# Performance work log

Hardware: AMD Instinct MI355X
Metric: run time of the kernel (lower is better)

The kernel has to match this reference:

```python
import math
import jax, jax.numpy as jnp
from jax import lax

D_MODEL = 1024
BATCH = 2
SEQ = 8192
DEPTH = 2

CHUNK = 64
Q_BLOCK = 128
ROPE_THETA = 500000.0
EPS = 1e-6

GLA_HEADS = 4
GLA_KEY_DIM = D_MODEL // 2
GLA_VAL_DIM = D_MODEL
GLA_DK = GLA_KEY_DIM // GLA_HEADS
GLA_DV = GLA_VAL_DIM // GLA_HEADS
GLA_LOW_RANK = 16
GLA_GATE_NORMALIZER = 16.0

SSM_D_INNER = 2 * D_MODEL
SSM_HEAD_DIM = 64
SSM_HEADS = SSM_D_INNER // SSM_HEAD_DIM
SSM_GROUPS = 4
SSM_HEADS_PER_GROUP = SSM_HEADS // SSM_GROUPS
SSM_STATE = 128
SSM_CONV_W = 4
SSM_BC_WIDTH = SSM_GROUPS * SSM_STATE
SSM_CONV_DIM = SSM_D_INNER + 2 * SSM_BC_WIDTH

DIFF_HEADS = 8
DIFF_HEAD_DIM = 64
DIFF_V_DIM = 2 * DIFF_HEAD_DIM
DIFF_QK_WIDTH = DIFF_HEADS * 2 * DIFF_HEAD_DIM
DIFF_V_WIDTH = DIFF_HEADS * DIFF_V_DIM
ROT_DIM = DIFF_HEAD_DIM // 4
DIFF_SUBLN_EPS = 1e-5

N_BRANCHES = 3
D_FF = 4 * D_MODEL

IN_SPLITS = (GLA_KEY_DIM, GLA_KEY_DIM, GLA_VAL_DIM, GLA_LOW_RANK, GLA_VAL_DIM,
             SSM_D_INNER, SSM_CONV_DIM, SSM_HEADS,
             DIFF_QK_WIDTH, DIFF_QK_WIDTH, DIFF_V_WIDTH,
             N_BRANCHES * D_MODEL)
IN_COLS = (GLA_KEY_DIM + GLA_KEY_DIM + GLA_VAL_DIM + GLA_LOW_RANK + GLA_VAL_DIM
           + SSM_D_INNER + SSM_CONV_DIM + SSM_HEADS
           + DIFF_QK_WIDTH + DIFF_QK_WIDTH + DIFF_V_WIDTH + N_BRANCHES * D_MODEL)


F32 = jnp.float32


def _rms(x, eps=EPS):
    xf = x.astype(F32)
    return xf * lax.rsqrt(jnp.mean(xf * xf, axis=-1, keepdims=True) + eps)


def rmsnorm(x, g):
    return (_rms(x) * g.astype(F32)).astype(x.dtype)


def _split_points():
    pts = []
    acc = 0
    for s in IN_SPLITS[:-1]:
        acc += s
        pts.append(acc)
    return pts


def segsum(t):
    T = t.shape[-1]
    tr = jnp.broadcast_to(t[..., :, None], t.shape + (T,))
    strict = jnp.tril(jnp.ones((T, T), bool), -1)
    cs = jnp.cumsum(jnp.where(strict, tr, 0.0), axis=-2)
    return jnp.where(jnp.tril(jnp.ones((T, T), bool)), cs, -jnp.inf)


def gla_mixer(q, k, v, gk_low, g_out, w_gk2, b_gk, norm_g):
    bsz, s_len, _ = q.shape
    nc = s_len // CHUNK
    gk = jax.nn.log_sigmoid(gk_low.astype(F32) @ w_gk2.astype(F32) + b_gk.astype(F32)) / GLA_GATE_NORMALIZER

    def to_chunks(t, d):
        return t.astype(F32).reshape(bsz, nc, CHUNK, GLA_HEADS, d).transpose(1, 0, 3, 2, 4)

    qc = to_chunks(q, GLA_DK) * (GLA_DK ** -0.5)
    kc = to_chunks(k, GLA_DK)
    vc = to_chunks(v, GLA_DV)
    bc = jnp.cumsum(to_chunks(gk, GLA_DK), axis=-2)
    causal = jnp.tril(jnp.ones((CHUNK, CHUNK), bool))

    def step(state, inp):
        qi, ki, vi, bi = inp
        o_inter = jnp.einsum('bhcd,bhde->bhce', qi * jnp.exp(bi), state)
        rel = bi[:, :, :, None, :] - bi[:, :, None, :, :]
        decay = jnp.exp(jnp.where(causal[:, :, None], rel, -jnp.inf))
        scores = jnp.einsum('bhid,bhjd,bhijd->bhij', qi, ki, decay)
        o = o_inter + jnp.einsum('bhij,bhje->bhie', scores, vi)
        b_last = bi[:, :, -1:, :]
        state = state * jnp.exp(b_last)[:, :, 0, :, None] + jnp.einsum(
            'bhcd,bhce->bhde', ki * jnp.exp(b_last - bi), vi)
        return state, o

    s0 = jnp.zeros((bsz, GLA_HEADS, GLA_DK, GLA_DV), F32)
    _, o = lax.scan(step, s0, (qc, kc, vc, bc))
    o = o.transpose(1, 0, 3, 2, 4).reshape(bsz, s_len, GLA_HEADS, GLA_DV)
    g = g_out.astype(F32).reshape(bsz, s_len, GLA_HEADS, GLA_DV)
    o = _rms(o) * norm_g.astype(F32) * jax.nn.silu(g)
    return o.reshape(bsz, s_len, GLA_VAL_DIM).astype(q.dtype)


def ssd_mixer(z, xbc, dt_raw, conv_w, conv_b, dt_bias, a_log, d_skip, norm_g):
    bsz, s_len, _ = z.shape
    nc = s_len // CHUNK
    G, R, P, N = SSM_GROUPS, SSM_HEADS_PER_GROUP, SSM_HEAD_DIM, SSM_STATE
    xp = jnp.pad(xbc.astype(F32), ((0, 0), (SSM_CONV_W - 1, 0), (0, 0)))
    conv = conv_b.astype(F32)
    for i in range(SSM_CONV_W):
        conv = conv + xp[:, i:i + s_len, :] * conv_w[i].astype(F32)
    xbc = jax.nn.silu(conv)
    xs = xbc[..., :SSM_D_INNER]
    bm = xbc[..., SSM_D_INNER:SSM_D_INNER + SSM_BC_WIDTH]
    cm = xbc[..., SSM_D_INNER + SSM_BC_WIDTH:]
    dt = jax.nn.softplus(dt_raw.astype(F32) + dt_bias.astype(F32))
    a = -jnp.exp(a_log.astype(F32))

    x_c = xs.reshape(bsz, nc, CHUNK, G, R, P)
    dtc = dt.reshape(bsz, nc, CHUNK, G, R)
    xdt = x_c * dtc[..., None]
    bc = bm.reshape(bsz, nc, CHUNK, G, N)
    cc = cm.reshape(bsz, nc, CHUNK, G, N)
    da = (dtc * a.reshape(G, R)).transpose(0, 3, 4, 1, 2)
    a_cum = jnp.cumsum(da, axis=-1)

    lmat = jnp.exp(segsum(da))
    y_diag = jnp.einsum('bclgn,bcsgn,bgrcls,bcsgrp->bclgrp', cc, bc, lmat, xdt)
    decay_states = jnp.exp(a_cum[..., -1:] - a_cum)
    states = jnp.einsum('bclgn,bgrcl,bclgrp->bcgrpn', bc, decay_states, xdt)
    states = jnp.concatenate([jnp.zeros_like(states[:, :1]), states], axis=1)
    chunk_decay = jnp.exp(segsum(jnp.pad(a_cum[..., -1], ((0, 0), (0, 0), (0, 0), (1, 0)))))
    states = jnp.einsum('bgrzc,bcgrpn->bzgrpn', chunk_decay, states)[:, :-1]
    y_off = jnp.einsum('bclgn,bcgrpn,bgrcl->bclgrp', cc, states, jnp.exp(a_cum))
    y = y_diag + y_off + x_c * d_skip.astype(F32).reshape(G, R)[:, :, None]
    y = y.reshape(bsz, s_len, SSM_D_INNER) * jax.nn.silu(z.astype(F32))
    y = _rms(y.reshape(bsz, s_len, G, SSM_D_INNER // G)).reshape(bsz, s_len, SSM_D_INNER)
    return (y * norm_g.astype(F32)).astype(z.dtype)


def partial_rope(t, cos, sin):
    half = ROT_DIM // 2
    t1 = t[..., :half]
    t2 = t[..., half:ROT_DIM]
    return jnp.concatenate([t1 * cos - t2 * sin, t2 * cos + t1 * sin, t[..., ROT_DIM:]], axis=-1)


def diff_mixer(q, k, v, positions, lq1, lk1, lq2, lk2, norm_g, lambda_init):
    bsz, s_len, _ = q.shape
    nb = s_len // Q_BLOCK
    q = q.astype(F32).reshape(bsz, s_len, DIFF_HEADS, 2, DIFF_HEAD_DIM)
    k = k.astype(F32).reshape(bsz, s_len, DIFF_HEADS, 2, DIFF_HEAD_DIM)
    v = v.astype(F32).reshape(bsz, s_len, DIFF_HEADS, DIFF_V_DIM)
    inv_freq = ROPE_THETA ** (-jnp.arange(0, ROT_DIM, 2, dtype=F32) / ROT_DIM)
    ang = positions.astype(F32)[..., None] * inv_freq
    cos = jnp.cos(ang)[:, :, None, None, :]
    sin = jnp.sin(ang)[:, :, None, None, :]
    q = partial_rope(q, cos, sin)
    k = partial_rope(k, cos, sin)
    lam = (jnp.exp(jnp.sum(lq1.astype(F32) * lk1.astype(F32)))
           - jnp.exp(jnp.sum(lq2.astype(F32) * lk2.astype(F32))) + lambda_init)

    qb = q.reshape(bsz, nb, Q_BLOCK, DIFF_HEADS, 2, DIFF_HEAD_DIM).transpose(1, 0, 3, 4, 2, 5)
    kt = k.transpose(0, 2, 3, 1, 4)
    vt = v.transpose(0, 2, 1, 3)
    key_chunk = jnp.arange(s_len) // CHUNK
    scale = DIFF_HEAD_DIM ** -0.5

    def attend(args):
        q_blk, blk = args
        q_chunk = (blk * Q_BLOCK + jnp.arange(Q_BLOCK)) // CHUNK
        allowed = key_chunk[None, :] <= q_chunk[:, None]
        s = jnp.einsum('bhtqd,bhtkd->bhtqk', q_blk, kt) * scale
        p = jax.nn.softmax(jnp.where(allowed, s, -jnp.inf), axis=-1)
        w = p[:, :, 0] - lam * p[:, :, 1]
        return jnp.einsum('bhqk,bhkd->bhqd', w, vt)

    o = lax.map(attend, (qb, jnp.arange(nb)))
    o = o.transpose(1, 0, 3, 2, 4).reshape(bsz, s_len, DIFF_HEADS, DIFF_V_DIM)
    o = _rms(o, DIFF_SUBLN_EPS) * norm_g.astype(F32) * (1.0 - lambda_init)
    return o.reshape(bsz, s_len, DIFF_V_WIDTH).astype(positions.dtype if False else jnp.result_type(norm_g))


def setup_inputs(seed: int = 0) -> dict:
    key = jax.random.key(seed)
    ks = jax.random.split(key, 32)

    def nrm(k, shape, scale):
        return jax.random.normal(k, shape, F32) * scale

    x = jax.random.normal(ks[0], (BATCH, SEQ, D_MODEL), F32)
    offset = jax.random.randint(ks[1], (BATCH,), 0, 4096, dtype=jnp.int32)
    positions = offset[:, None] + jnp.arange(SEQ, dtype=jnp.int32)[None, :]
    dt = jnp.exp(jax.random.uniform(ks[10], (DEPTH, SSM_HEADS), F32, math.log(1e-3), math.log(1e-1)))
    return {
        'x': x,
        'positions': positions,
        'norm_mix_g': 1.0 + nrm(ks[2], (DEPTH, D_MODEL), 0.01),
        'w_in': nrm(ks[3], (DEPTH, D_MODEL, IN_COLS), D_MODEL ** -0.5),
        'b_gate': nrm(ks[4], (DEPTH, N_BRANCHES * D_MODEL), 0.01),
        'gla_w_gk2': nrm(ks[5], (DEPTH, GLA_LOW_RANK, GLA_KEY_DIM), GLA_LOW_RANK ** -0.5),
        'gla_b_gk': nrm(ks[6], (DEPTH, GLA_KEY_DIM), 0.01),
        'gla_norm_g': 1.0 + nrm(ks[7], (DEPTH, GLA_DV), 0.01),
        'ssm_conv_w': nrm(ks[8], (DEPTH, SSM_CONV_W, SSM_CONV_DIM), SSM_CONV_W ** -0.5),
        'ssm_conv_b': nrm(ks[9], (DEPTH, SSM_CONV_DIM), 0.01),
        'ssm_dt_bias': dt + jnp.log(-jnp.expm1(-dt)),
        'ssm_a_log': jnp.log(jax.random.uniform(ks[11], (DEPTH, SSM_HEADS), F32, 1.0, 16.0)),
        'ssm_d': 1.0 + nrm(ks[12], (DEPTH, SSM_HEADS), 0.01),
        'ssm_norm_g': 1.0 + nrm(ks[13], (DEPTH, SSM_D_INNER), 0.01),
        'diff_lq1': nrm(ks[14], (DEPTH, DIFF_HEAD_DIM), 0.1),
        'diff_lk1': nrm(ks[15], (DEPTH, DIFF_HEAD_DIM), 0.1),
        'diff_lq2': nrm(ks[16], (DEPTH, DIFF_HEAD_DIM), 0.1),
        'diff_lk2': nrm(ks[17], (DEPTH, DIFF_HEAD_DIM), 0.1),
        'diff_norm_g': 1.0 + nrm(ks[18], (DEPTH, DIFF_V_DIM), 0.01),
        'w_br_gla': nrm(ks[19], (DEPTH, GLA_VAL_DIM, D_MODEL), GLA_VAL_DIM ** -0.5),
        'w_br_ssm': nrm(ks[20], (DEPTH, SSM_D_INNER, D_MODEL), SSM_D_INNER ** -0.5),
        'w_br_diff': nrm(ks[21], (DEPTH, DIFF_V_WIDTH, D_MODEL), DIFF_V_WIDTH ** -0.5),
        'w_out': nrm(ks[22], (DEPTH, D_MODEL, D_MODEL), D_MODEL ** -0.5),
        'norm_mlp_g': 1.0 + nrm(ks[23], (DEPTH, D_MODEL), 0.01),
        'w_mlp_up': nrm(ks[24], (DEPTH, D_MODEL, D_FF), D_MODEL ** -0.5),
        'w_mlp_down': nrm(ks[25], (DEPTH, D_FF, D_MODEL), D_FF ** -0.5),
        'norm_final_g': 1.0 + nrm(ks[26], (D_MODEL,), 0.01),
    }


# ... rest of the reference not shown
```

## Files before the change

kernel.hip:

```cpp
#include <hip/hip_runtime.h>
#include <hip/hip_cooperative_groups.h>
#include <cstdio>
#include <cstdint>
namespace cg = cooperative_groups;

#define LAS __attribute__((address_space(3)))
#define DI __device__ __forceinline__
typedef unsigned short bf16_t;
typedef short bf16x8 __attribute__((ext_vector_type(8)));
typedef short s16x4 __attribute__((ext_vector_type(4)));
typedef float f32x4 __attribute__((ext_vector_type(4)));
typedef float f32x16 __attribute__((ext_vector_type(16)));
typedef unsigned u32x4 __attribute__((ext_vector_type(4)));
typedef unsigned u32x2 __attribute__((ext_vector_type(2)));
typedef float f32x2_t __attribute__((ext_vector_type(2)));
typedef __bf16 bf16x2_t __attribute__((ext_vector_type(2)));

DI unsigned pk2(float lo, float hi) { f32x2_t v = {lo, hi}; bf16x2_t b = __builtin_convertvector(v, bf16x2_t); return __builtin_bit_cast(unsigned, b); }
DI bf16_t f2bf(float f) { return (bf16_t)(pk2(f, 0.f) & 0xffffu); }
DI float bf2f(unsigned b) { return __uint_as_float(b << 16); }
DI float bflo(unsigned w) { return __uint_as_float(w << 16); }
DI float bfhi(unsigned w) { return __uint_as_float(w & 0xffff0000u); }
DI f32x4 mfma16(bf16x8 a, bf16x8 b, f32x4 c) { return __builtin_amdgcn_mfma_f32_16x16x32_bf16(a, b, c, 0, 0, 0); }
DI f32x16 mfma32(bf16x8 a, bf16x8 b, f32x16 c) { return __builtin_amdgcn_mfma_f32_32x32x16_bf16(a, b, c, 0, 0, 0); }
// ... 434 lines not shown
#pragma unroll
            for (int nb = 0; nb < 2; ++nb) *(f32x4*)(states + ((size_t)(w * 16 + mb * 2 + nb) * 64 + lane) * 4) = S[mb][nb];
        if (tid < 128) ((float*)(ws + WS_DECG))[un * 128 + tid] = dtot;
    }
}
DI void gla_scan(const Params& p) {
    const int gid = blockIdx.x * 512 + opaque_tid();
    for (int it = gid; it < 65536; it += gridDim.x * 512) {
        const int chain = it >> 13, e = it & 8191, b = chain >> 2, h = chain & 3;
        const int tile = (e >> 6) & 15, lane = e & 63, d0 = 16 * (tile >> 1) + (lane >> 4) * 4;
        f32x4* st = (f32x4*)(p.ws + WS_STG); const float* dec = (const float*)(p.ws + WS_DECG);
        f32x4 run = (f32x4){0.f, 0.f, 0.f, 0.f};
        for (int hb = 0; hb < 4; ++hb) {
            f32x4 u[8];
#pragma unroll
            for (int s = 0; s < 8; ++s) u[s] = st[(size_t)((b * 32 + hb * 8 + s) * 4 + h) * 8192 + e];
            asm volatile("" ::: "memory");
#pragma unroll
            for (int s = 0; s < 8; ++s) { const int un = (b * 32 + hb * 8 + s) * 4 + h; const f32x4 dc = *(const f32x4*)(dec + un * 128 + d0);
                st[(size_t)un * 8192 + e] = run; run = run * dc + u[s]; }
        }
    }
}

constexpr int S_ACUM = 0, S_DTV = 256, S_MISC = 512, S_XDT = 1024, S_XD2 = 10240, S_BN = 19456, S_BT = 36864, S_CN = 55296, S_GL = 72704, S_SB = 81920;
DI float softplusf_(float x) { const float e = __expf(x); return x > 20.f ? x : (x < -10.f ? e : __logf(1.f + e)); }
template <int MODE> DI void ssd_unit(const Params& p, int l, int un, LAS unsigned char* lds) {
    const int tid = opaque_tid(), lane = tid & 63, w = __builtin_amdgcn_readfirstlane(tid >> 6), r16 = lane & 15, quad = lane >> 4;
    const int sc = un >> 5, head = un & 31, g = head >> 3, tok0 = sc * 256;
    unsigned char* ws = p.ws;
    bf16_t* Zb = (bf16_t*)(ws + WS_R + (size_t)(head >> 4) * BLK) + (head & 15) * 64;
    const bf16_t* Xb = (const bf16_t*)(ws + WS_R + (size_t)(2 + (head >> 4)) * BLK) + (head & 15) * 64;
    const bf16_t* BCb = (const bf16_t*)(ws + WS_R + 4 * BLK);
    const float* small = (const float*)(ws + WS_SMALL);
    float* ssq = (float*)(ws + WS_SSQ);
    float* states = (float*)(ws + WS_STS) + (size_t)un * 8192;
    const float* cw = p.in[8] + (size_t)l * 4 * 3072; const float* cbias = p.in[9] + l * 3072;
    const float dtb = p.in[10][l * 32 + head], aneg = -__expf(p.in[11][l * 32 + head]), Dh = p.in[12][l * 32 + head];
    f32x4 st[4];
    if (MODE == 3) {
#pragma unroll
        for (int pb = 0; pb < 4; ++pb) { st[pb] = *(const f32x4*)(states + ((size_t)(w * 4 + pb) * 64 + lane) * 4);
            *(LAS u32x2*)(lds + S_SB + (16 * pb + r16) * 272 + (16 * w + quad * 4) * 2) = (u32x2){pk2(st[pb][0], st[pb][1]), pk2(st[pb][2], st[pb][3])}; }
    } else {
#pragma unroll
        for (int pb = 0; pb < 4; ++pb) st[pb] = (f32x4){0.f, 0.f, 0.f, 0.f};
    }
    const int px = tid & 63, tq = tid >> 6;
    float wx[4];
#pragma unroll
    for (int i = 0; i < 4; ++i) wx[i] = cw[i * 3072 + head * 64 + px];
    const float bx = cbias[head * 64 + px];
    float atot = 0.f;
    for (int j = 0; j < 4; ++j) {
        const int t0 = tok0 + 64 * j, s0 = t0 & (SEQ - 1);
        if (w == 0) {
            const float dt = softplusf_(small[(size_t)(t0 + lane) * 64 + 16 + head] + dtb);
            float cs = dt * aneg;
#pragma unroll
            for (int o = 1; o < 64; o <<= 1) { const float v = __shfl_up(cs, o); if (lane >= o) cs += v; }
            ((LAS float*)(lds + S_ACUM))[lane] = cs; ((LAS float*)(lds + S_DTV))[lane] = dt;
            if (lane == 63) ((LAS float*)(lds + S_MISC))[0] = cs;
        }
        __syncthreads();
        const float alast = ((const LAS float*)(lds + S_MISC))[0];
        atot += alast;
        {
            float xv[11];
#pragma unroll
            for (int k = 0; k < 11; ++k) { const int tt = tq * 8 - 3 + k; xv[k] = (s0 + tt >= 0) ? bf2f(Xb[(size_t)(t0 + tt) * 1024 + px]) : 0.f; }
            unsigned a1[4], a2[4]; float e1[2], e2[2];
#pragma unroll
            for (int i = 0; i < 8; ++i) { const int t = tq * 8 + i;
                const float cv = bx + xv[i] * wx[0] + xv[i + 1] * wx[1] + xv[i + 2] * wx[2] + xv[i + 3] * wx[3];
                const float xd = siluf_(cv) * ((const LAS float*)(lds + S_DTV))[t];
                e1[i & 1] = xd; e2[i & 1] = xd * __expf(alast - ((const LAS float*)(lds + S_ACUM))[t]);
                if (i & 1) { a1[i >> 1] = pk2(e1[0], e1[1]); a2[i >> 1] = pk2(e2[0], e2[1]); } }
            *(LAS u32x4*)(lds + S_XDT + px * 144 + tq * 16) = (u32x4){a1[0], a1[1], a1[2], a1[3]};
            *(LAS u32x4*)(lds + S_XD2 + px * 144 + tq * 16) = (u32x4){a2[0], a2[1], a2[2], a2[3]};
        }
        {
            const bf16_t* BCc = (const bf16_t*)(ws + WS_STG);
#pragma unroll
            for (int i = 0; i < 2; ++i) { const int pid = tid + 512 * i, c8 = pid >> 6, t = pid & 63;
                const u32x4 v = *(const u32x4*)(BCc + (size_t)(t0 + t) * 1024 + g * 128 + c8 * 8);
                if (MODE == 3) *(LAS u32x4*)(lds + S_BN + t * 272 + c8 * 16) = v;
                LAS bf16_t* bt = (LAS bf16_t*)(lds + S_BT) + (c8 * 8) * 72 + t;
#pragma unroll
                for (int e = 0; e < 4; ++e) { bt[(2 * e) * 72] = (bf16_t)(v[e] & 0xffffu); bt[(2 * e + 1) * 72] = (bf16_t)(v[e] >> 16); }
                if (MODE == 3) { const u32x4 cv = *(const u32x4*)(BCc + (size_t)(t0 + t) * 1024 + 512 + g * 128 + c8 * 8); *(LAS u32x4*)(lds + S_CN + t * 272 + c8 * 16) = cv; } }
        }
        __syncthreads();
        if (MODE == 3) {
            f32x4 y[2];
#pragma unroll
            for (int e = 0; e < 2; ++e) { const int x = 2 * w + e, tb = x >> 2, sb = x & 3;
                f32x4 a = (f32x4){0.f, 0.f, 0.f, 0.f};
                if (sb <= tb) a = mm16<4>(a, lds + S_BN + sb * 16 * 272, 272, lds + S_CN + tb * 16 * 272, 272, lane);
                const int t = 16 * tb + r16, sb0 = 16 * sb + quad * 4;
                const float act = ((const LAS float*)(lds + S_ACUM))[t], dtt = ((const LAS float*)(lds + S_DTV))[t];
                float v[4];
#pragma unroll
                for (int jj = 0; jj < 4; ++jj) { const int s = sb0 + jj; float val = 0.f;
                    if (s <= t) val = a[jj] * __expf(act - ((const LAS float*)(lds + S_ACUM))[s]);
                    if (s == t) val += Dh * __builtin_amdgcn_rcpf(dtt);
                    v[jj] = val; }
                *(LAS u32x2*)(lds + S_GL + t * 144 + sb0 * 2) = (u32x2){pk2(v[0], v[1]), pk2(v[2], v[3])};
                const int pb = sb;
                y[e] = mm16<4>((f32x4){0.f, 0.f, 0.f, 0.f}, lds + S_SB + pb * 16 * 272, 272, lds + S_CN + tb * 16 * 272, 272, lane);
                y[e] = y[e] * __expf(act);
            }
            __syncthreads();
#pragma unroll
            for (int e = 0; e < 2; ++e) { const int x = 2 * w + e, tb = x >> 2, pb = x & 3;
                y[e] = mm16<2>(y[e], lds + S_XDT + pb * 16 * 144, 144, lds + S_GL + tb * 16 * 144, 144, lane);
                const int t = 16 * tb + r16; bf16_t* zp = Zb + (size_t)(t0 + t) * 1024 + 16 * pb + quad * 4;
                const u32x2 zw = *(const u32x2*)zp;
                f32x4 r; r[0] = y[e][0] * siluf_(bflo(zw.x)); r[1] = y[e][1] * siluf_(bfhi(zw.x)); r[2] = y[e][2] * siluf_(bflo(zw.y)); r[3] = y[e][3] * siluf_(bfhi(zw.y));
                float ss = r[0] * r[0] + r[1] * r[1] + r[2] * r[2] + r[3] * r[3];
                ss += __shfl_xor(ss, 16); ss += __shfl_xor(ss, 32);
                if (quad == 0) atomicAdd(ssq + (size_t)(t0 + t) * 4 + g, ss);
                *(u32x2*)zp = (u32x2){pk2(r[0], r[1]), pk2(r[2], r[3])}; }
        }
        {
            const float da = __expf(alast);
#pragma unroll
            for (int pb = 0; pb < 4; ++pb) { st[pb] = st[pb] * da;
                st[pb] = mm16<2>(st[pb], lds + S_BT + w * 16 * 144, 144, lds + S_XD2 + pb * 16 * 144, 144, lane);
                if (MODE == 3) *(LAS u32x2*)(lds + S_SB + (16 * pb + r16) * 272 + (16 * w + quad * 4) * 2) = (u32x2){pk2(st[pb][0], st[pb][1]), pk2(st[pb][2], st[pb][3])}; }
        }
        __syncthreads();
    }
    if (MODE == 1) {
#pragma unroll
        for (int pb = 0; pb < 4; ++pb) *(f32x4*)(states + ((size_t)(w * 4 + pb) * 64 + lane) * 4) = st[pb];
        if (tid == 0) ((float*)(ws + WS_DECS))[un] = __expf(atot);
    }
}

DI void conv_bc(const Params& p, int l) {
    const bf16_t* BC = (const bf16_t*)(p.ws + WS_R + 4 * BLK); bf16_t* O = (bf16_t*)(p.ws + WS_STG);
    const float* cw = p.in[8] + (size_t)l * 4 * 3072 + 2048; const float* cb = p.in[9] + l * 3072 + 2048;
    const int gt = blockIdx.x * 512 + opaque_tid();
    for (int it = gt; it < 1024 * 256; it += gridDim.x * 512) {
        const int c = it & 1023, r0 = (it >> 10) * 64;
        const float w0 = cw[c], w1 = cw[3072 + c], w2 = cw[2 * 3072 + c], w3 = cw[3 * 3072 + c], b = cb[c];
        float x0 = 0.f, x1 = 0.f, x2 = 0.f;
        if ((r0 & (SEQ - 1)) != 0) { x0 = bf2f(BC[(size_t)(r0 - 3) * 1024 + c]); x1 = bf2f(BC[(size_t)(r0 - 2) * 1024 + c]); x2 = bf2f(BC[(size_t)(r0 - 1) * 1024 + c]); }
#pragma unroll 8
        for (int i = 0; i < 64; ++i) { const float x3 = bf2f(BC[(size_t)(r0 + i) * 1024 + c]); const float cv = b + x0 * w0 + x1 * w1 + x2 * w2 + x3 * w3;
            O[(size_t)(r0 + i) * 1024 + c] = f2bf(siluf_(cv)); x0 = x1; x1 = x2; x2 = x3; }
    }
}
DI void ssd_scan(const Params& p) {
    const int gid = blockIdx.x * 512 + opaque_tid();
    for (int it = gid; it < 131072; it += gridDim.x * 512) {
        const int chain = it >> 11, e = it & 2047, b = chain >> 5, head = chain & 31;
        f32x4* st = (f32x4*)(p.ws + WS_STS); const float* dec = (const float*)(p.ws + WS_DECS);
        f32x4 run = (f32x4){0.f, 0.f, 0.f, 0.f};
        for (int hb = 0; hb < 4; ++hb) {
            f32x4 u[8];
#pragma unroll
            for (int s = 0; s < 8; ++s) u[s] = st[(size_t)((b * 32 + hb * 8 + s) * 32 + head) * 2048 + e];
            asm volatile("" ::: "memory");
#pragma unroll
            for (int s = 0; s < 8; ++s) { const int un = (b * 32 + hb * 8 + s) * 32 + head; const float dc = dec[un];
                st[(size_t)un * 2048 + e] = run; run = run * dc + u[s]; }
        }
    }
}

typedef short v4i16_t __attribute__((ext_vector_type(4)));
DI s16x4 vtr(const LAS unsigned char* p) { return __builtin_bit_cast(s16x4, __builtin_amdgcn_ds_read_tr16_b64_v4i16((LAS v4i16_t*)p)); }
constexpr int A_K = 0, A_V = 34816, A_X = 0, A_Y = 65536, A_NG = 100352;
DI void attn_unit(const Params& p, int b, int h, int qb, float lam, float oscale, LAS unsigned char* lds) {
    const int tid = opaque_tid(), lane = tid & 63, w = __builtin_amdgcn_readfirstlane(tid >> 6), rg = w & 3, sub = w >> 2, q = lane & 31, hh = lane >> 5;
    bf16_t* Qd = (bf16_t*)(p.ws + WS_R + 4 * BLK); const bf16_t* Kd = (const bf16_t*)(p.ws + WS_R + 5 * BLK); const bf16_t* Vd = (const bf16_t*)(p.ws + WS_R + 6 * BLK);
    const int tok0 = b * SEQ + qb * 128;
    bf16x8 qf[4];
    { const bf16_t* qp = Qd + (size_t)(tok0 + rg * 32 + q) * 1024 + h * 128 + sub * 64 + hh * 8;
#pragma unroll
      for (int ks = 0; ks < 4; ++ks) qf[ks] = *(const bf16x8*)(qp + ks * 16); }
    const int NT = 2 * qb + 2;
    u32x4 kr[2], vr[2];
    const int prow = tid >> 4, pc16 = tid & 15;
#define ATT_LOAD(t) do { _Pragma("unroll") for (int i_ = 0; i_ < 2; ++i_) { const size_t off_ = (size_t)(b * SEQ + (t) * 64 + prow + 32 * i_) * 1024 + h * 128 + pc16 * 8; \
        kr[i_] = *(const u32x4*)(Kd + off_); vr[i_] = *(const u32x4*)(Vd + off_); } } while (0)
#define ATT_STORE(buf) do { _Pragma("unroll") for (int i_ = 0; i_ < 2; ++i_) { const int o_ = (buf) * 17408 + (prow + 32 * i_) * 272 + pc16 * 16; \
        *(LAS u32x4*)(lds + A_K + o_) = kr[i_]; *(LAS u32x4*)(lds + A_V + (buf) * 18432 + (prow + 32 * i_) * 288 + pc16 * 16) = vr[i_]; } } while (0)
    f32x16 o[4];
#pragma unroll
    for (int db = 0; db < 4; ++db)
#pragma unroll
        for (int i = 0; i < 16; ++i) o[db][i] = 0.f;
    float m_run = -1e30f, l_run = 0.f;
    const float C2 = 0.18033688011112042f;
    ATT_LOAD(0); ATT_STORE(0); ATT_LOAD(1);
    __syncthreads();
    const int i16 = lane & 15, blk = (lane >> 4) & 1;
    for (int t = 0; t < NT; ++t) {
        if (t + 1 < NT) ATT_STORE((t + 1) & 1);
        if (t + 2 < NT) ATT_LOAD(t + 2);
        if (t <= 2 * qb + (rg >> 1)) {
            const LAS unsigned char* Kb = lds + A_K + (t & 1) * 17408; const LAS unsigned char* Vb = lds + A_V + (t & 1) * 18432;
            f32x16 s0, s1;
#pragma unroll
            for (int i = 0; i < 16; ++i) { s0[i] = 0.f; s1[i] = 0.f; }
#pragma unroll
            for (int ks = 0; ks < 4; ++ks) { const LAS unsigned char* kp = Kb + q * 272 + (sub * 64 + ks * 16 + hh * 8) * 2;
                s0 = mfma32(*(const LAS bf16x8*)kp, qf[ks], s0); s1 = mfma32(*(const LAS bf16x8*)(kp + 32 * 272), qf[ks], s1); }
            float mx = fmaxf(s0[0], s1[0]);
#pragma unroll
            for (int i = 1; i < 16; ++i) mx = fmaxf(mx, fmaxf(s0[i], s1[i]));
            mx = fmaxf(mx, __shfl_xor(mx, 32));
            const float m_new = fmaxf(m_run, mx), negm = -m_new * C2;
            if (__any(m_new > m_run)) {
                const float alpha = __builtin_amdgcn_exp2f((m_run - m_new) * C2);
                l_run *= alpha;
#pragma unroll
                for (int db = 0; db < 4; ++db)
#pragma unroll
                    for (int i = 0; i < 16; ++i) o[db][i] *= alpha;
            }
            float sum = 0.f;
#pragma unroll
            for (int i = 0; i < 16; ++i) { s0[i] = __builtin_amdgcn_exp2f(fmaf(s0[i], C2, negm)); s1[i] = __builtin_amdgcn_exp2f(fmaf(s1[i], C2, negm)); sum += s0[i] + s1[i]; }
            l_run += sum; m_run = m_new;
            bf16x8 pf[2][2];
#pragma unroll
            for (int s = 0; s < 2; ++s) {
                pf[0][s] = __builtin_bit_cast(bf16x8, (u32x4){pk2(s0[8 * s], s0[8 * s + 1]), pk2(s0[8 * s + 2], s0[8 * s + 3]), pk2(s0[8 * s + 4], s0[8 * s + 5]), pk2(s0[8 * s + 6], s0[8 * s + 7])});
                pf[1][s] = __builtin_bit_cast(bf16x8, (u32x4){pk2(s1[8 * s], s1[8 * s + 1]), pk2(s1[8 * s + 2], s1[8 * s + 3]), pk2(s1[8 * s + 4], s1[8 * s + 5]), pk2(s1[8 * s + 6], s1[8 * s + 7])}); }
#pragma unroll
            for (int kb = 0; kb < 2; ++kb)
#pragma unroll
                for (int s = 0; s < 2; ++s) { const LAS unsigned char* vp = Vb + (32 * kb + 16 * s + 4 * hh + (i16 >> 2)) * 288 + blk * 32 + (i16 & 3) * 8;
#pragma unroll
                    for (int db = 0; db < 4; ++db) { const s16x4 lo = vtr(vp + db * 64), hi = vtr(vp + db * 64 + 8 * 288);
                        const bf16x8 vf = (bf16x8){lo[0], lo[1], lo[2], lo[3], hi[0], hi[1], hi[2], hi[3]};
                        o[db] = mfma32(vf, pf[kb][s], o[db]); } }
        }
        __syncthreads();
    }
#undef ATT_LOAD
#undef ATT_STORE
    const float l_tot = l_run + __shfl_xor(l_run, 32);
    LAS float* X = (LAS float*)(lds + A_X) + rg * 4096;
    if (sub == 1) { const float inv = lam / l_tot;
#pragma unroll
        for (int db = 0; db < 4; ++db)
#pragma unroll
            for (int i = 0; i < 16; ++i) X[(db * 16 + i) * 64 + lane] = o[db][i] * inv; }
    __syncthreads();
    if (sub == 0) { const float inv = 1.f / l_tot; float ss = 0.f;
#pragma unroll
        for (int db = 0; db < 4; ++db)
#pragma unroll
            for (int i = 0; i < 16; ++i) { const float v = o[db][i] * inv - X[(db * 16 + i) * 64 + lane]; o[db][i] = v; ss += v * v; }
        ss += __shfl_xor(ss, 32);
        const float rs = rsqrtf(ss * (1.f / 128.f) + 1e-5f) * oscale;
        LAS bf16_t* Y = (LAS bf16_t*)(lds + A_Y) + rg * (32 * 136);
        const LAS float* ngl = (const LAS float*)(lds + A_NG);
#pragma unroll
        for (int db = 0; db < 4; ++db)
#pragma unroll
            for (int i = 0; i < 16; ++i) { const int dv = 32 * db + crow(i, hh); Y[q * 136 + dv] = f2bf(o[db][i] * rs * ngl[dv]); }
        asm volatile("s_waitcnt lgkmcnt(0)" ::: "memory");
#pragma unroll
        for (int k = 0; k < 8; ++k) { const int piece = lane + 64 * k, row = piece >> 4, c16 = piece & 15;
            const u32x4 v = *(const LAS u32x4*)((const LAS unsigned char*)Y + row * 272 + c16 * 16);
            *(u32x4*)(Qd + (size_t)(tok0 + rg * 32 + row) * 1024 + h * 128 + c16 * 8) = v; }
    }
    __syncthreads();
}
DI void attn_phase(const Params& p, int l, LAS unsigned char* lds) {
    const int tid = opaque_tid();
    float d1 = 0.f, d2 = 0.f;
    for (int i = 0; i < 64; ++i) { d1 += p.in[14][l * 64 + i] * p.in[15][l * 64 + i]; d2 += p.in[16][l * 64 + i] * p.in[17][l * 64 + i]; }
    const float lambda_init = (l == 0) ? 0.2f : 0.35550906759096934f;
    const float lam = expf(d1) - expf(d2) + lambda_init;
    if (tid < 128) ((LAS float*)(lds + A_NG))[tid] = p.in[18][l * 128 + tid];
    __syncthreads();
    for (int i = 0; i < 4; ++i)
        for (int vc = blockIdx.x; vc < 256; vc += gridDim.x) {
            const int bh = vc >> 4, s = vc & 15; const int qb = (i == 0) ? s : (i == 1) ? 31 - s : (i == 2) ? 32 + s : 63 - s;
            attn_unit(p, bh >> 3, bh & 7, qb, lam, 1.f - lambda_init, lds);
        }
}

DI void final_norm(const Params& p) {
    const float* rowsq = (const float*)(p.ws + WS_ROWSQ) + 4 * T; const float* g = p.in[26];
    const int gt = blockIdx.x * 512 + opaque_tid();
    for (int i = gt; i < T * 256; i += gridDim.x * 512) { const int row = i >> 8, c = (i & 255) * 4;
        const float rs = rsqrtf(rowsq[row] * (1.f / 1024.f) + EPS);
        f32x4 v = *(f32x4*)(p.out + (size_t)row * 1024 + c); const f32x4 gv = *(const f32x4*)(g + c);
        *(f32x4*)(p.out + (size_t)row * 1024 + c) = v * rs * gv; }
}


DI void gemv2(float* out, int ldo, const float* in, int ldi, const float* W, int ldw, int K, int N, int kchunk) {
    const int tid = opaque_tid(), lane = tid & 63, wave = __builtin_amdgcn_readfirstlane(tid >> 6);
    const int gw = blockIdx.x * 8 + wave, NGW = gridDim.x * 8, nstrip = (N + 63) / 64, nk = K / 128;
    for (int job = gw; job < nstrip * nk; job += NGW) {
        const int strip = job % nstrip, kq = job / nstrip, col = strip * 64 + lane; const bool ok = col < N;
        const float* wp = W + (size_t)(kq * 128) * ldw + (ok ? col : 0);
        const float* i0 = in + kq * 128; const float* i1 = in + ldi + kq * 128;
        float a0 = 0.f, a1 = 0.f;
        for (int kk = 0; kk < 2; ++kk) {
            const float h0 = i0[kk * 64 + lane], h1 = i1[kk * 64 + lane];
#pragma unroll
            for (int k = 0; k < 64; ++k) { const float wv = wp[(size_t)(kk * 64 + k) * ldw];
                a0 += __uint_as_float(__builtin_amdgcn_readlane(__float_as_uint(h0), k)) * wv; a1 += __uint_as_float(__builtin_amdgcn_readlane(__float_as_uint(h1), k)) * wv; }
        }
        if (ok) { atomicAdd(out + col, a0); atomicAdd(out + ldo + col, a1); }
    }
}
DI void side_init(const Params& p) {
    const int tid = opaque_tid(), lane = tid & 63, wave = __builtin_amdgcn_readfirstlane(tid >> 6);
    const int gt = blockIdx.x * 512 + tid, NTH = gridDim.x * 512, gw = blockIdx.x * 8 + wave, NGW = gridDim.x * 8;
    float* z = (float*)(p.ws + SB_PROJ);
    for (int i = gt; i < (int)((SB_END - SB_PROJ) / 4); i += NTH) z[i] = 0.f;
    float* hn = (float*)(p.ws + SB_HN);
    for (int r = gw; r < 128; r += NGW) { const int row = (r >> 6) * SEQ + (r & 63);
        const f32x4* xr = (const f32x4*)(p.in[0] + (size_t)row * 1024) + lane; f32x4 v[4]; float s2 = 0.f;
#pragma unroll
        for (int j = 0; j < 4; ++j) { v[j] = xr[64 * j]; s2 += v[j][0] * v[j][0] + v[j][1] * v[j][1] + v[j][2] * v[j][2] + v[j][3] * v[j][3]; }
        const float rs = rsqrtf(wave_sum(s2) * (1.f / 1024.f) + EPS);
#pragma unroll
        for (int j = 0; j < 4; ++j) { const f32x4 g = *((const f32x4*)p.in[2] + lane + 64 * j); *((f32x4*)(hn + (size_t)r * 1024) + lane + 64 * j) = v[j] * rs * g; } }
}
DI void side_kv(const Params& p) {
    const int tid = opaque_tid(), lane = tid & 63, wave = __builtin_amdgcn_readfirstlane(tid >> 6);
    const int gw = blockIdx.x * 8 + wave, NGW = gridDim.x * 8;
    const float* hn = (const float*)(p.ws + SB_HN); float* kv = (float*)(p.ws + SB_KV);
    for (int job = gw; job < 4096; job += NGW) {
        const int strip = job & 31, grp = (job >> 5) & 15, kq = job >> 9, col = strip * 64 + lane;
        const float* wp = p.in[3] + (size_t)(kq * 128) * INC + 9264 + col; const float* hp = hn + (size_t)(grp * 8) * 1024 + kq * 128;
        float a[8];
#pragma unroll
        for (int t = 0; t < 8; ++t) a[t] = 0.f;
        for (int kk = 0; kk < 2; ++kk) {
            float h[8];
#pragma unroll
            for (int t = 0; t < 8; ++t) h[t] = hp[t * 1024 + kk * 64 + lane];
#pragma unroll 16
            for (int k = 0; k < 64; ++k) { const float wv = wp[(size_t)(kk * 64 + k) * INC];
#pragma unroll
                for (int t = 0; t < 8; ++t) a[t] += __uint_as_float(__builtin_amdgcn_readlane(__float_as_uint(h[t]), k)) * wv; }
        }
#pragma unroll
        for (int t = 0; t < 8; ++t) atomicAdd(kv + (size_t)(grp * 8 + t) * 2048 + col, a[t]);
    }
}
DI void rope_cs(int pos, int i, float& cs, float& sn) {
    const double cf[8] = {0.15915494309189535, 0.03086376340470123, 0.005985185712713705, 0.001160663641240061, 0.00022507907903927653, 4.364795279280289e-05, 8.464330808241401e-06, 1.6414262627950345e-06};
    double c = cf[0];
#pragma unroll
    for (int q = 1; q < 8; ++q) c = (i == q) ? cf[q] : c;
    double rv = (double)pos * c; rv -= floor(rv); const float fr = (float)rv; sn = __builtin_amdgcn_sinf(fr); cs = __builtin_amdgcn_cosf(fr);
}
DI void side_mixers(const Params& p, int b, LAS unsigned char* lds) {
    const int tid = opaque_tid();
    const float* P = (const float*)(p.ws + SB_PROJ) + b * 14384; float* Y = (float*)(p.ws + SB_Y) + b * 4096; float* KV = (float*)(p.ws + SB_KV) + (size_t)b * 64 * 2048;
    LAS float* cx = (LAS float*)lds; LAS float* ypre = cx + 3072; LAS float* lg = ypre + 2048; LAS float* pr = lg + 1024; LAS float* red = pr + 1024; LAS float* qr = red + 64;
    const int* pos = (const int*)p.in[1] + b * SEQ;
    __syncthreads();
    if (tid < 4) { float qk = 0.f, vv = 0.f; for (int d = 0; d < 128; ++d) qk += P[tid * 128 + d] * P[512 + tid * 128 + d]; for (int d = 0; d < 256; ++d) { const float v = P[1024 + tid * 256 + d]; vv += v * v; }
        red[tid] = qk * 0.08838834764831845f; red[4 + tid] = vv * (1.f / 256.f); }
    for (int c = tid; c < 3072; c += 512) cx[c] = siluf_(p.in[9][c] + p.in[8][3 * 3072 + c] * P[5136 + c]);
    if (tid < 32) red[8 + tid] = softplusf_(P[8208 + tid] + p.in[10][tid]);
    __syncthreads();
    for (int i = tid; i < 1024; i += 512) { const int h = i >> 8; const float p00 = red[h], o = p00 * P[1024 + i];
        Y[i] = o * rsqrtf(p00 * p00 * red[4 + h] + EPS) * p.in[7][i & 255] * siluf_(P[2064 + i]); }
    if (tid < 4) { float cb = 0.f; for (int n = 0; n < 128; ++n) cb += cx[2560 + tid * 128 + n] * cx[2048 + tid * 128 + n]; red[40 + tid] = cb; }
    __syncthreads();
    for (int i = tid; i < 2048; i += 512) { const int head = i >> 6; ypre[i] = (red[40 + (head >> 3)] * red[8 + head] + p.in[12][head]) * cx[i] * siluf_(P[3088 + i]); }
    __syncthreads();
    if (tid < 4) { float ss = 0.f; for (int i = 0; i < 512; ++i) ss += ypre[tid * 512 + i] * ypre[tid * 512 + i]; red[44 + tid] = rsqrtf(ss * (1.f / 512.f) + EPS); }
    __syncthreads();
    for (int i = tid; i < 2048; i += 512) Y[1024 + i] = ypre[i] * red[44 + (i >> 9)] * p.in[13][i];
    for (int i = tid; i < 1024; i += 512) { const int d = i & 63; float v = P[8240 + i];
        if (d < 16) { float cs, sn; rope_cs(pos[0], d & 7, cs, sn); const float o = (d < 8) ? P[8240 + i + 8] : P[8240 + i - 8]; v = (d < 8) ? v * cs - o * sn : v * cs + o * sn; }
        qr[i] = v; }
    for (int it = tid; it < 8192; it += 512) { const int j = it >> 7, hs = (it >> 3) & 15, d = it & 7; float cs, sn; rope_cs(pos[j], d, cs, sn);
        float* kp = KV + (size_t)j * 2048 + hs * 64 + d; const float k1 = kp[0], k2 = kp[8]; kp[0] = k1 * cs - k2 * sn; kp[8] = k2 * cs + k1 * sn; }
    __threadfence_block();
    __syncthreads();
    for (int i = tid; i < 1024; i += 512) { const int hs = i >> 6, j = i & 63; const float* kp = KV + (size_t)j * 2048 + hs * 64; float sacc = 0.f;
        for (int d = 0; d < 64; ++d) sacc += qr[hs * 64 + d] * kp[d];
        lg[i] = sacc * 0.125f; }
    __syncthreads();
    if (tid < 16) { float m = -1e30f; for (int j = 0; j < 64; ++j) m = fmaxf(m, lg[tid * 64 + j]); float sum = 0.f; for (int j = 0; j < 64; ++j) { const float e = expf(lg[tid * 64 + j] - m); pr[tid * 64 + j] = e; sum += e; }
        const float inv = 1.f / sum; for (int j = 0; j < 64; ++j) pr[tid * 64 + j] *= inv; }
    __syncthreads();
    float d1 = 0.f, d2 = 0.f;
    for (int i = 0; i < 64; ++i) { d1 += p.in[14][i] * p.in[15][i]; d2 += p.in[16][i] * p.in[17][i]; }
    const float lam = expf(d1) - expf(d2) + 0.2f;
    for (int i = tid; i < 1024; i += 512) { const int h = i >> 7; float o = 0.f;
        for (int j = 0; j < 64; ++j) o += (pr[(2 * h) * 64 + j] - lam * pr[(2 * h + 1) * 64 + j]) * KV[(size_t)j * 2048 + 1024 + i];
        ypre[i] = o; }
    __syncthreads();
    if (tid < 8) { float ss = 0.f; for (int i = 0; i < 128; ++i) ss += ypre[tid * 128 + i] * ypre[tid * 128 + i]; red[48 + tid] = rsqrtf(ss * (1.f / 128.f) + 1e-5f) * 0.8f; }
    __syncthreads();
    for (int i = tid; i < 1024; i += 512) Y[3072 + i] = ypre[i] * red[48 + (i >> 7)] * p.in[18][i & 127];
    float* G = (float*)(p.ws + SB_GATE) + b * 3072;
    for (int i = tid; i < 3072; i += 512) G[i] = sigmoidf_(P[11312 + i] + p.in[4][i]);
    __syncthreads();
}
DI void side_glue(const Params& p, int step, int b, LAS unsigned char* lds) {
    const int tid = opaque_tid(); unsigned char* ws = p.ws; LAS float* red = (LAS float*)lds;
    if (step == 4) {
        const float* G = (const float*)(ws + SB_GATE) + b * 3072; const float* BR = (const float*)(ws + SB_BR) + b * 3072;
        for (int c = tid; c < 1024; c += 512) { ((float*)(ws + SB_MIX))[b * 1024 + c] = G[c] * BR[c] + G[1024 + c] * BR[1024 + c] + G[2048 + c] * BR[2048 + c];
            ((float*)(ws + SB_XM))[b * 1024 + c] = p.in[0][(size_t)b * SEQ * 1024 + c]; }
    } else if (step == 6 || step == 100) {
        const float* src = (const float*)(ws + (step == 6 ? SB_XM : SB_X1)) + b * 1024; float* dst = (float*)(ws + (step == 6 ? SB_H2 : SB_HN1)) + b * 1024;
        const float* g = step == 6 ? p.in[23] : p.in[2] + 1024;
        __syncthreads();
        float s2 = 0.f; for (int c = tid; c < 1024; c += 512) s2 += src[c] * src[c];
        s2 = wave_sum(s2); if ((tid & 63) == 0) red[tid >> 6] = s2;
        __syncthreads();
        float tot = 0.f; for (int w = 0; w < 8; ++w) tot += red[w];
        const float rs = rsqrtf(tot * (1.f / 1024.f) + EPS);
        for (int c = tid; c < 1024; c += 512) dst[c] = src[c] * rs * g[c];
        if (step == 100) { const size_t row = (size_t)b * SEQ; bf16_t* xb = (bf16_t*)(ws + WS_XB);
            for (int c = tid; c < 1024; c += 512) { p.out[row * 1024 + c] = src[c]; xb[row * 1024 + c] = f2bf(src[c]); }
            if (tid == 0) ((float*)(ws + WS_ROWSQ))[2 * T + row] = tot; }
        __syncthreads();
    } else if (step == 8) {
        const float* up = (const float*)(ws + SB_UP) + b * 4096; float* hh = (float*)(ws + SB_HH) + b * 4096;
        for (int c = tid; c < 4096; c += 512) { const float r = fmaxf(up[c], 0.f); hh[c] = r * r; }
        for (int c = tid; c < 1024; c += 512) ((float*)(ws + SB_X1))[b * 1024 + c] = ((const float*)(ws + SB_XM))[b * 1024 + c];
    }
}
DI void side_phase(const Params& p, int l, int k, LAS unsigned char* lds) {
    unsigned char* ws = p.ws; const int bid = blockIdx.x;
    if (l == 0) {
        if (k == 0) side_init(p);
        else if (k == 1) { gemv2((float*)(ws + SB_PROJ), 14384, (const float*)(ws + SB_HN), 64 * 1024, p.in[3], INC, 1024, INC, 128); side_kv(p); }
        else if (k == 2) { if (bid < 2) side_mixers(p, bid, lds); }
        else if (k == 3) { float* br = (float*)(ws + SB_BR); const float* y = (const float*)(ws + SB_Y);
            gemv2(br, 3072, y, 4096, p.in[19], 1024, 1024, 1024, 128); gemv2(br + 1024, 3072, y + 1024, 4096, p.in[20], 1024, 2048, 1024, 128); gemv2(br + 2048, 3072, y + 3072, 4096, p.in[21], 1024, 1024, 1024, 128); }
        else if (k == 4) { if (bid < 2) side_glue(p, 4, bid, lds); }
        else if (k == 5) gemv2((float*)(ws + SB_XM), 1024, (const float*)(ws + SB_MIX), 1024, p.in[22], 1024, 1024, 1024, 128);
        else if (k == 6) { if (bid < 2) side_glue(p, 6, bid, lds); }
        else if (k == 7) gemv2((float*)(ws + SB_UP), 4096, (const float*)(ws + SB_H2), 1024, p.in[24], 4096, 1024, 4096, 128);
        else if (k == 8) { if (bid < 2) side_glue(p, 8, bid, lds); }
        else if (k == 9) gemv2((float*)(ws + SB_X1), 1024, (const float*)(ws + SB_HH), 4096, p.in[25], 1024, 4096, 1024, 128);
    } else {
        if (k == 0) { if (bid < 2) side_glue(p, 100, bid, lds); }
        else if (k == 1) gemv2((float*)(ws + SB_QK1), 1024, (const float*)(ws + SB_HN1), 1024, p.in[3] + (size_t)1024 * INC, INC, 1024, 1024, 128);
    }
}


DI void grid_bar(unsigned* ctr, unsigned target) {
    asm volatile("s_waitcnt vmcnt(0)" ::: "memory");
    __syncthreads();
    if (threadIdx.x == 0) {
        __builtin_amdgcn_fence(__ATOMIC_RELEASE, "agent");
        asm volatile("s_waitcnt vmcnt(0)" ::: "memory");
        __hip_atomic_fetch_add(ctr, 1u, __ATOMIC_RELAXED, __HIP_MEMORY_SCOPE_AGENT);
        while (__hip_atomic_load(ctr, __ATOMIC_RELAXED, __HIP_MEMORY_SCOPE_AGENT) < target) __builtin_amdgcn_s_sleep(8);
        __builtin_amdgcn_fence(__ATOMIC_ACQUIRE, "agent");
        asm volatile("s_waitcnt vmcnt(0)" ::: "memory");
    }
    __syncthreads();
}

constexpr int NPHASE = 31, PPL = 15;
#ifndef PH_MASK
#define PH_MASK 0xFFFFFFFFu
#endif
#define EN(k_) ((PH_MASK >> (k_)) & 1u)
constexpr int LDS_BYTES = 147456;
template <bool COOP> __global__ void __launch_bounds__(512, 2) mk(Params p) {
    extern __shared__ __attribute__((aligned(16))) unsigned char lds_raw[];
    LAS unsigned char* lds = (LAS unsigned char*)lds_raw;
    unsigned char* ws = p.ws;
    float* rowsq = (float*)(ws + WS_ROWSQ);
    bf16_t* xb = (bf16_t*)(ws + WS_XB); bf16_t* mixb = (bf16_t*)(ws + WS_MIXB); bf16_t* R = (bf16_t*)(ws + WS_R);
    const unsigned char* wt = ws + WS_WT;
    const int G = gridDim.x, bid = blockIdx.x;
    for (int ph = p.ph_lo; ph < p.ph_hi; ++ph) {
        if (ph == 30) { final_norm(p); }
        else {
            const int l = ph / PPL, k = ph % PPL;
            if (EN(0) && k == 0) phase_prep(p, l, lds);
            else if (k == 1 || k == 6) {
                const bool gd = (k == 1);
                pg8::Gemm g{xb, (const bf16_t*)(wt + (gd ? WT_GD : WT_S)), T, gd ? 8448 : 6144, 1024, 1024, 1024};
                pg8::StaticOrder S; S.init(T, g.N, G, bid);
                EpiIn E{R, rowsq + (2 * l) * T, (float*)(ws + WS_SMALL), gd ? 32 : -1, gd ? 3 : 5, gd ? 7 : -1,
                        p.in[4] + l * 3072 + (gd ? 0 : 1024), p.in[4] + l * 3072 + 2048};
                pg8::gemm_phase(lds, g, S, E);
            }
            else if (EN(2) && k == 2) { rope_pass(p); for (int un = bid; un < 256; un += G) gla_unit<1>(p, l, un, lds); }
            else if (EN(3) && k == 3) { gla_scan(p); attn_phase(p, l, lds); }
            else if (EN(4) && k == 4) { for (int un = bid; un < 256; un += G) gla_unit<3>(p, l, un, lds); }
            else if (k == 5 || k == 11) {
                const int nrun = (k == 5) ? 2 : 4;
                for (int r = 0; r < nrun; ++r) {
                    pg8::Gemm g; EpiMix E;
                    if (k == 5) {
                        g = pg8::Gemm{R + (size_t)(r == 0 ? 2 : 4) * (BLK / 2), (const bf16_t*)(wt + (r == 0 ? WT_GLA : WT_DIFF)), T, 1024, 1024, 1024, 1024};
                        E = EpiMix{mixb, R + (size_t)(r == 0 ? 3 : 7) * (BLK / 2), nullptr, 0, r == 0 ? 1 : 0};
                    } else {
                        g = pg8::Gemm{R + (size_t)(r >> 1) * (BLK / 2) + (r & 1) * 512, (const bf16_t*)(wt + WT_SSM) + r * 512, T, 1024, 512, 1024, 2048};
                        E = EpiMix{mixb, R + (size_t)5 * (BLK / 2), (const float*)(ws + WS_SSQ), r, 0};
                    }
                    pg8::StaticOrder S; S.init(T, 1024, G, bid);
                    pg8::gemm_phase(lds, g, S, E);
                }
            }
            else if (k == 7) { conv_bc(p, l); }
            else if (k == 8) { for (int un = bid; un < 2048; un += G) ssd_unit<1>(p, l, un, lds); }
            else if (k == 9) { ssd_scan(p); }
            else if (k == 10) { for (int un = bid; un < 2048; un += G) ssd_unit<3>(p, l, un, lds); }
            else if (k == 12 || k == 14) {
                const bool dn = (k == 14);
                pg8::Gemm g{dn ? R : mixb, (const bf16_t*)(wt + (dn ? WT_DOWN : WT_OUT)), T, 1024, dn ? 4096 : 1024, dn ? 4096 : 1024, dn ? 4096 : 1024};
                pg8::StaticOrder S; S.init(T, 1024, G, bid);
                EpiRes E{(l == 0 && !dn) ? p.in[0] : p.out, p.out, xb, rowsq + (2 * l + (dn ? 2 : 1)) * T};
                pg8::gemm_phase(lds, g, S, E);
            }
            else if (k == 13) {
                pg8::Gemm g{xb, (const bf16_t*)(wt + WT_UP), T, 4096, 1024, 1024, 1024};
                pg8::StaticOrder S; S.init(T, 4096, G, bid);
                EpiUp E{R, rowsq + (2 * l + 1) * T};
                pg8::gemm_phase(lds, g, S, E);
            }
        }
        if (ph < 30) side_phase(p, ph / PPL, ph % PPL, lds);
        if (COOP) { if (ph + 1 < p.ph_hi) { if (ph == p.ph_lo) cg::this_grid().sync(); else grid_bar((unsigned*)(ws + WS_BAR), (unsigned)(ph - p.ph_lo) * (unsigned)gridDim.x); } }
    }
}

extern "C" void kernel_launch(void* const* d_in, const int* in_sizes, int n_in, void* d_out, int out_size, void* d_ws, size_t ws_size, hipStream_t stream) {
    static int grid = 0;
    if (grid == 0) {
        if (n_in != 27 || out_size != T * 1024 || ws_size < WS_END) { fprintf(stderr, "kernel_launch: unexpected shapes/ws (n_in %d out %d ws %zu need %zu)\n", n_in, out_size, ws_size, (size_t)WS_END); grid = -1; return; }
        int dev = 0, cus = 0, per_cu = 0;
        (void)hipGetDevice(&dev); (void)hipDeviceGetAttribute(&cus, hipDeviceAttributeMultiprocessorCount, dev);
        (void)hipFuncSetAttribute((const void*)mk<true>, hipFuncAttributeMaxDynamicSharedMemorySize, LDS_BYTES);
        (void)hipOccupancyMaxActiveBlocksPerMultiprocessor(&per_cu, (const void*)mk<true>, 512, LDS_BYTES);
        if (per_cu < 1) fprintf(stderr, "kernel_launch: occupancy query says %d blocks/CU\n", per_cu);
        (void)hipGetLastError();
        grid = cus;
    }
    if (grid < 0) return;
    Params p{};
    for (int i = 0; i < 27; ++i) p.in[i] = (const float*)d_in[i];
    p.out = (float*)d_out; p.ws = (unsigned char*)d_ws;
    p.ph_lo = 0; p.ph_hi = NPHASE;
    (void)hipMemsetAsync((unsigned char*)d_ws + WS_BAR, 0, 256, stream);
    void* args[] = {&p};
    hipError_t e = hipLaunchCooperativeKernel((const void*)mk<true>, dim3(grid), dim3(512), args, LDS_BYTES, stream);
    if (e != hipSuccess) fprintf(stderr, "cooperative launch failed: %s (grid %d)\n", hipGetErrorString(e), grid);
}
```

Before: 6.117 ms.

## Add specialized SSD local-state kernel and XCD-aware work unit remapping

Replaces the generic ssd_unit<1> chunk-state pass with a dedicated ssd_local routine. It computes the dt cumulative sum, applies the x-channel causal convolution inline, scales by the decay weights, stages B transposed in LDS, and produces the per-chunk states with MFMA. It also adds a block-to-unit remapping (vcu) that spreads consecutive units across the 8 XCDs, intended to improve L2 locality and balance for the GLA, attention and SSD loops. The extra inline conv and LDS staging add code complexity, and the remap only applies when the grid size is a multiple of 8.

```diff
diff --git a/kernel.hip b/kernel.hip
--- a/kernel.hip
+++ b/kernel.hip
@@ -610,6 +610,62 @@
             O[(size_t)(r0 + i) * 1024 + c] = f2bf(siluf_(cv)); x0 = x1; x1 = x2; x2 = x3; }
     }
 }
+
+constexpr int L_ACUM = 0, L_DTV = 1024, L_TOT = 2048, L_XD2 = 2304, L_BT = 36096;
+DI void ssd_local(const Params& p, int l, int un, LAS unsigned char* lds) {
+    const int tid = opaque_tid(), lane = tid & 63, w = __builtin_amdgcn_readfirstlane(tid >> 6);
+    const int sc = un >> 5, head = un & 31, g = head >> 3, tok0 = sc * 256, s0 = tok0 & (SEQ - 1);
+    unsigned char* ws = p.ws;
+    const bf16_t* Xb = (const bf16_t*)(ws + WS_R + (size_t)(2 + (head >> 4)) * BLK) + (head & 15) * 64;
+    const bf16_t* BCc = (const bf16_t*)(ws + WS_STG);
+    const float* small = (const float*)(ws + WS_SMALL);
+    float* states = (float*)(ws + WS_STS) + (size_t)un * 8192;
+    const float* cw = p.in[8] + (size_t)l * 4 * 3072; const float* cbias = p.in[9] + l * 3072;
+    const float dtb = p.in[10][l * 32 + head], aneg = -__expf(p.in[11][l * 32 + head]);
+    if (w < 4) {
+        const int t = w * 64 + lane; const float dt = softplusf_(small[(size_t)(tok0 + t) * 64 + 16 + head] + dtb);
+        float cs = dt * aneg;
+#pragma unroll
+        for (int o = 1; o < 64; o <<= 1) { const float v = __shfl_up(cs, o); if (lane >= o) cs += v; }
+        ((LAS float*)(lds + L_ACUM))[t] = cs; ((LAS float*)(lds + L_DTV))[t] = dt;
+        if (lane == 63) ((LAS float*)(lds + L_TOT))[w] = cs;
+    }
+    __syncthreads();
+    const float t0_ = ((const LAS float*)(lds + L_TOT))[0], t1_ = ((const LAS float*)(lds + L_TOT))[1], t2_ = ((const LAS float*)(lds + L_TOT))[2], t3_ = ((const LAS float*)(lds + L_TOT))[3];
+    const float atot = t0_ + t1_ + t2_ + t3_;
+    {
+        const int px = tid & 63, tq = tid >> 6;
+        float wx[4];
+#pragma unroll
+        for (int i = 0; i < 4; ++i) wx[i] = cw[i * 3072 + head * 64 + px];
+        const float bx = cbias[head * 64 + px];
+        const float offq = (tq >= 6) ? t0_ + t1_ + t2_ : (tq >= 4) ? t0_ + t1_ : (tq >= 2) ? t0_ : 0.f;
+#pragma unroll
+        for (int c4 = 0; c4 < 4; ++c4) { const int tb = tq * 32 + c4 * 8;
+            float xv[11];
+#pragma unroll
+            for (int k = 0; k < 11; ++k) { const int tt = tb - 3 + k; xv[k] = (s0 + tt >= 0) ? bf2f(Xb[(size_t)(tok0 + tt) * 1024 + px]) : 0.f; }
+            unsigned a2[4]; float e2[2];
+#pragma unroll
+            for (int i = 0; i < 8; ++i) { const int t = tb + i;
+                const float cv = bx + xv[i] * wx[0] + xv[i + 1] * wx[1] + xv[i + 2] * wx[2] + xv[i + 3] * wx[3];
+                e2[i & 1] = siluf_(cv) * ((const LAS float*)(lds + L_DTV))[t] * __expf(atot - offq - ((const LAS float*)(lds + L_ACUM))[t]);
+                if (i & 1) a2[i >> 1] = pk2(e2[0], e2[1]); }
+            *(LAS u32x4*)(lds + L_XD2 + px * 528 + tb * 2) = (u32x4){a2[0], a2[1], a2[2], a2[3]}; }
+    }
+#pragma unroll
+    for (int i = 0; i < 8; ++i) { const int pid = tid + 512 * i, c8 = pid >> 8, t = pid & 255;
+        const u32x4 v = *(const u32x4*)(BCc + (size_t)(tok0 + t) * 1024 + g * 128 + c8 * 8);
+        LAS bf16_t* bt = (LAS bf16_t*)(lds + L_BT) + (c8 * 8) * 264 + t;
+#pragma unroll
+        for (int e = 0; e < 4; ++e) { bt[(2 * e) * 264] = (bf16_t)(v[e] & 0xffffu); bt[(2 * e + 1) * 264] = (bf16_t)(v[e] >> 16); } }
+    __syncthreads();
+#pragma unroll
+    for (int pb = 0; pb < 4; ++pb) { const f32x4 st = mm16<8>((f32x4){0.f, 0.f, 0.f, 0.f}, lds + L_BT + w * 16 * 528, 528, lds + L_XD2 + pb * 16 * 528, 528, lane);
+        *(f32x4*)(states + ((size_t)(w * 4 + pb) * 64 + lane) * 4) = st; }
+    if (tid == 0) ((float*)(ws + WS_DECS))[un] = __expf(atot);
+    __syncthreads();
+}
 DI void ssd_scan(const Params& p) {
     const int gid = blockIdx.x * 512 + opaque_tid();
     for (int it = gid; it < 131072; it += gridDim.x * 512) {
@@ -731,7 +787,7 @@
     }
     __syncthreads();
 }
-DI void attn_phase(const Params& p, int l, LAS unsigned char* lds) {
+DI void attn_phase(const Params& p, int l, LAS unsigned char* lds, int vcu) {
     const int tid = opaque_tid();
     float d1 = 0.f, d2 = 0.f;
     for (int i = 0; i < 64; ++i) { d1 += p.in[14][l * 64 + i] * p.in[15][l * 64 + i]; d2 += p.in[16][l * 64 + i] * p.in[17][l * 64 + i]; }
@@ -740,7 +796,7 @@
     if (tid < 128) ((LAS float*)(lds + A_NG))[tid] = p.in[18][l * 128 + tid];
     __syncthreads();
     for (int i = 0; i < 4; ++i)
-        for (int vc = blockIdx.x; vc < 256; vc += gridDim.x) {
+        for (int vc = vcu; vc < 256; vc += gridDim.x) {
             const int bh = vc >> 4, s = vc & 15; const int qb = (i == 0) ? s : (i == 1) ? 31 - s : (i == 2) ? 32 + s : 63 - s;
             attn_unit(p, bh >> 3, bh & 7, qb, lam, 1.f - lambda_init, lds);
         }
@@ -940,6 +996,7 @@
     bf16_t* xb = (bf16_t*)(ws + WS_XB); bf16_t* mixb = (bf16_t*)(ws + WS_MIXB); bf16_t* R = (bf16_t*)(ws + WS_R);
     const unsigned char* wt = ws + WS_WT;
     const int G = gridDim.x, bid = blockIdx.x;
+    const int vcu = (G % 8 == 0) ? (bid % 8) * (G / 8) + bid / 8 : bid;
     for (int ph = p.ph_lo; ph < p.ph_hi; ++ph) {
         if (ph == 30) { final_norm(p); }
         else {
@@ -953,9 +1010,9 @@
                         p.in[4] + l * 3072 + (gd ? 0 : 1024), p.in[4] + l * 3072 + 2048};
                 pg8::gemm_phase(lds, g, S, E);
             }
-            else if (EN(2) && k == 2) { rope_pass(p); for (int un = bid; un < 256; un += G) gla_unit<1>(p, l, un, lds); }
-            else if (EN(3) && k == 3) { gla_scan(p); attn_phase(p, l, lds); }
-            else if (EN(4) && k == 4) { for (int un = bid; un < 256; un += G) gla_unit<3>(p, l, un, lds); }
+            else if (EN(2) && k == 2) { rope_pass(p); for (int un = vcu; un < 256; un += G) gla_unit<1>(p, l, un, lds); }
+            else if (EN(3) && k == 3) { gla_scan(p); attn_phase(p, l, lds, vcu); }
+            else if (EN(4) && k == 4) { for (int un = vcu; un < 256; un += G) gla_unit<3>(p, l, un, lds); }
             else if (k == 5 || k == 11) {
                 const int nrun = (k == 5) ? 2 : 4;
                 for (int r = 0; r < nrun; ++r) {
@@ -972,9 +1029,9 @@
                 }
             }
             else if (k == 7) { conv_bc(p, l); }
-            else if (k == 8) { for (int un = bid; un < 2048; un += G) ssd_unit<1>(p, l, un, lds); }
+            else if (k == 8) { for (int un = vcu; un < 2048; un += G) ssd_local(p, l, un, lds); }
             else if (k == 9) { ssd_scan(p); }
-            else if (k == 10) { for (int un = bid; un < 2048; un += G) ssd_unit<3>(p, l, un, lds); }
+            else if (k == 10) { for (int un = vcu; un < 2048; un += G) ssd_unit<3>(p, l, un, lds); }
             else if (k == 12 || k == 14) {
                 const bool dn = (k == 14);
                 pg8::Gemm g{dn ? R : mixb, (const bf16_t*)(wt + (dn ? WT_DOWN : WT_OUT)), T, 1024, dn ? 4096 : 1024, dn ? 4096 : 1024, dn ? 4096 : 1024};
```

Result: no change. 6.037 ms (-1.3%).
